# Kernel tuning notes

Measured on AMD Instinct MI355X. Metric: run time of the kernel, lower is better.

Reference implementation:

```python
"""Hybrid interleaved decoder trunk: 4 layers alternating multi-head latent attention (MLA,
DeepSeek-V3 style, decoupled rotary key) and a Griffin/Hawk recurrent block (RG-LRU), each
followed by a dense squared-ReLU MLP. Every sub-layer uses sandwich RMSNorm (pre + post);
the post-normed output is added to the residual stream.

Inputs:  x (BATCH, SEQ, D_MODEL) float32, positions (BATCH, SEQ) int32, per-layer weights.
Output:  (BATCH, SEQ, D_MODEL).
"""
import math
import jax, jax.numpy as jnp
from jax import lax

D_MODEL = 1024
BATCH = 2
SEQ = 16384
DEPTH = 4

N_MIXERS = 2
N_MLA = (DEPTH + 1) // 2
N_LRU = DEPTH // 2

MLA_HEADS = 8
QK_NOPE_DIM = 128
QK_ROPE_DIM = 64
V_HEAD_DIM = 128
Q_LORA_RANK = 384
KV_LORA_RANK = 256
ROPE_THETA = 10000.0
Q_BLOCK = 128
ATTN_SCALE = 1.0 / math.sqrt(QK_NOPE_DIM + QK_ROPE_DIM)

LRU_WIDTH = D_MODEL
LRU_BLOCKS = 8
LRU_BLOCK_SIZE = LRU_WIDTH // LRU_BLOCKS
CONV_WIDTH = 4
LRU_C = 8.0

FFN_HIDDEN = 4 * D_MODEL
NORM_EPS = 1e-6


def _rmsnorm(x, g):
    x32 = x.astype(jnp.float32)
    y = x32 * lax.rsqrt(jnp.mean(x32 * x32, axis=-1, keepdims=True) + NORM_EPS)
    return (y * g.astype(jnp.float32)).astype(x.dtype)


def _rotary(x, cos, sin):
    half = x.shape[-1] // 2
    x1, x2 = x[..., :half], x[..., half:]
    return jnp.concatenate([x1 * cos - x2 * sin, x2 * cos + x1 * sin], axis=-1)


def _mla(h, positions, w_in, q_norm, kv_norm, w_uq, w_ukv, w_o):
    B, S, _ = h.shape
    H = MLA_HEADS
    proj = h @ w_in
    c_q = _rmsnorm(proj[..., :Q_LORA_RANK], q_norm)
    c_kv = _rmsnorm(proj[..., Q_LORA_RANK:Q_LORA_RANK + KV_LORA_RANK], kv_norm)
    k_rope = proj[..., Q_LORA_RANK + KV_LORA_RANK:]
    q = (c_q @ w_uq).reshape(B, S, H, QK_NOPE_DIM + QK_ROPE_DIM)
    q_nope, q_rope = q[..., :QK_NOPE_DIM], q[..., QK_NOPE_DIM:]
    kv = (c_kv @ w_ukv).reshape(B, S, H, QK_NOPE_DIM + V_HEAD_DIM)
    k_nope, v = kv[..., :QK_NOPE_DIM], kv[..., QK_NOPE_DIM:]

    inv_freq = ROPE_THETA ** (-jnp.arange(0, QK_ROPE_DIM, 2, dtype=jnp.float32) / QK_ROPE_DIM)
    ang = positions.astype(jnp.float32)[..., None] * inv_freq
    cos, sin = jnp.cos(ang).astype(h.dtype), jnp.sin(ang).astype(h.dtype)
    q_rope = _rotary(q_rope, cos[:, :, None, :], sin[:, :, None, :])
    k_rope = _rotary(k_rope, cos, sin)

    nqb = S // Q_BLOCK
    qn_b = q_nope.reshape(B, nqb, Q_BLOCK, H, QK_NOPE_DIM).transpose(1, 0, 2, 3, 4)
    qr_b = q_rope.reshape(B, nqb, Q_BLOCK, H, QK_ROPE_DIM).transpose(1, 0, 2, 3, 4)
    kpos = jnp.arange(S)

    def attend(args):
        qn, qr, blk = args
        s = (jnp.einsum('bqhd,bkhd->bhqk', qn, k_nope)
             + jnp.einsum('bqhr,bkr->bhqk', qr, k_rope)).astype(jnp.float32) * ATTN_SCALE
        qpos = blk * Q_BLOCK + jnp.arange(Q_BLOCK)
        s = jnp.where(kpos[None, :] <= qpos[:, None], s, -jnp.inf)
        p = jax.nn.softmax(s, axis=-1).astype(v.dtype)
        return jnp.einsum('bhqk,bkhd->bqhd', p, v)

    o = lax.map(attend, (qn_b, qr_b, jnp.arange(nqb)))
    o = o.transpose(1, 0, 2, 3, 4).reshape(B, S, H * V_HEAD_DIM)
    return o @ w_o


def _rglru_block(h, w_in, conv_w, conv_b, w_a, b_a, w_x, b_x, lam, w_out):
    B, S, _ = h.shape
    proj = h @ w_in
    gate = jax.nn.gelu(proj[..., :LRU_WIDTH], approximate=True)
    rec = proj[..., LRU_WIDTH:]
    xp = jnp.pad(rec, ((0, 0), (CONV_WIDTH - 1, 0), (0, 0)))
    xc = conv_b + sum(xp[:, k:k + S] * conv_w[k] for k in range(CONV_WIDTH))
    xc32 = xc.astype(jnp.float32)
    xb = xc32.reshape(B, S, LRU_BLOCKS, LRU_BLOCK_SIZE)
    r = jax.nn.sigmoid(jnp.einsum('bsnc,ncd->bsnd', xb, w_a.astype(jnp.float32)).reshape(B, S, LRU_WIDTH)
                       + b_a.astype(jnp.float32))
    i = jax.nn.sigmoid(jnp.einsum('bsnc,ncd->bsnd', xb, w_x.astype(jnp.float32)).reshape(B, S, LRU_WIDTH)
                       + b_x.astype(jnp.float32))
    log_a = -LRU_C * r * jax.nn.softplus(-lam.astype(jnp.float32))
    a = jnp.exp(log_a)
    b = jnp.sqrt(-jnp.expm1(2.0 * log_a)) * (i * xc32)

    def combine(left, right):
        a1, b1 = left
        a2, b2 = right
        return a1 * a2, a2 * b1 + b2

    _, hs = lax.associative_scan(combine, (a, b), axis=1)
    return (gate * hs.astype(h.dtype)) @ w_out


def _sq_relu_mlp(h, w_up, w_down):
    u = jax.nn.relu(h @ w_up)
    return (u * u) @ w_down


def setup_inputs(seed: int = 0) -> dict:
    key = jax.random.key(seed)
    ks = jax.random.split(key, 24)
    f32 = jnp.float32

    def nrm(k, shape, fan_in):
        return jax.random.normal(k, shape, f32) * (fan_in ** -0.5)

    def gain(k, shape):
        return 1.0 + 0.05 * jax.random.normal(k, shape, f32)

    x = jax.random.normal(ks[0], (BATCH, SEQ, D_MODEL), f32)
    positions = jnp.broadcast_to(jnp.arange(SEQ, dtype=jnp.int32), (BATCH, SEQ))
    mla_in = Q_LORA_RANK + KV_LORA_RANK + QK_ROPE_DIM
    u = jax.random.uniform(ks[14], (N_LRU, LRU_WIDTH), f32, 0.9, 0.999)
    s0 = u ** (1.0 / LRU_C)
    lam = jnp.log(s0) - jnp.log1p(-s0)
    return {
        "x": x,
        "positions": positions,
        "mix_pre_norm": gain(ks[1], (DEPTH, D_MODEL)),
        "mix_post_norm": gain(ks[2], (DEPTH, D_MODEL)),
        "ffn_pre_norm": gain(ks[3], (DEPTH, D_MODEL)),
        "ffn_post_norm": gain(ks[4], (DEPTH, D_MODEL)),
        "mla_w_in": nrm(ks[5], (N_MLA, D_MODEL, mla_in), D_MODEL),
        "mla_q_norm": gain(ks[6], (N_MLA, Q_LORA_RANK)),
        "mla_kv_norm": gain(ks[7], (N_MLA, KV_LORA_RANK)),
        "mla_w_uq": nrm(ks[8], (N_MLA, Q_LORA_RANK, MLA_HEADS * (QK_NOPE_DIM + QK_ROPE_DIM)), Q_LORA_RANK),
        "mla_w_ukv": nrm(ks[9], (N_MLA, KV_LORA_RANK, MLA_HEADS * (QK_NOPE_DIM + V_HEAD_DIM)), KV_LORA_RANK),
        "mla_w_o": nrm(ks[10], (N_MLA, MLA_HEADS * V_HEAD_DIM, D_MODEL), MLA_HEADS * V_HEAD_DIM),
        "lru_w_in": nrm(ks[11], (N_LRU, D_MODEL, 2 * LRU_WIDTH), D_MODEL),
        "lru_conv_w": nrm(ks[12], (N_LRU, CONV_WIDTH, LRU_WIDTH), CONV_WIDTH),
        "lru_conv_b": 0.01 * jax.random.normal(ks[13], (N_LRU, LRU_WIDTH), f32),
        "lru_w_a": nrm(ks[15], (N_LRU, LRU_BLOCKS, LRU_BLOCK_SIZE, LRU_BLOCK_SIZE), LRU_BLOCK_SIZE),
        "lru_b_a": 0.01 * jax.random.normal(ks[16], (N_LRU, LRU_WIDTH), f32),
        "lru_w_x": nrm(ks[17], (N_LRU, LRU_BLOCKS, LRU_BLOCK_SIZE, LRU_BLOCK_SIZE), LRU_BLOCK_SIZE),
        "lru_b_x": 0.01 * jax.random.normal(ks[18], (N_LRU, LRU_WIDTH), f32),
        "lru_lambda": lam,
        "lru_w_out": nrm(ks[19], (N_LRU, LRU_WIDTH, D_MODEL), LRU_WIDTH),
        "ffn_w_up": nrm(ks[20], (DEPTH, D_MODEL, FFN_HIDDEN), D_MODEL),
        "ffn_w_down": nrm(ks[21], (DEPTH, FFN_HIDDEN, D_MODEL), FFN_HIDDEN),
    }


def reference(x, positions, mix_pre_norm, mix_post_norm, ffn_pre_norm, ffn_post_norm,
              mla_w_in, mla_q_norm, mla_kv_norm, mla_w_uq, mla_w_ukv, mla_w_o,
              lru_w_in, lru_conv_w, lru_conv_b, lru_w_a, lru_b_a, lru_w_x, lru_b_x,
              lru_lambda, lru_w_out, ffn_w_up, ffn_w_down):
    for layer in range(DEPTH):
        j = layer // N_MIXERS
        hn = _rmsnorm(x, mix_pre_norm[layer])
        if layer % N_MIXERS == 0:
            y = _mla(hn, positions, mla_w_in[j], mla_q_norm[j], mla_kv_norm[j],
                     mla_w_uq[j], mla_w_ukv[j], mla_w_o[j])
        else:
            y = _rglru_block(hn, lru_w_in[j], lru_conv_w[j], lru_conv_b[j], lru_w_a[j], lru_b_a[j],
                             lru_w_x[j], lru_b_x[j], lru_lambda[j], lru_w_out[j])
        x = x + _rmsnorm(y, mix_post_norm[layer])
        hn = _rmsnorm(x, ffn_pre_norm[layer])
        y = _sq_relu_mlp(hn, ffn_w_up[layer], ffn_w_down[layer])
        x = x + _rmsnorm(y, ffn_post_norm[layer])
    return x
```

## Files before the change

### kernel.hip

```cpp
#include <hip/hip_runtime.h>
#include <hip/hip_bf16.h>
#include <hip/hip_cooperative_groups.h>
#include <cstdio>
#include <cstdint>
namespace cg = cooperative_groups;

__device__ __forceinline__ float xor1f(float v)  { return __int_as_float(__builtin_amdgcn_mov_dpp(__float_as_int(v), 0xB1, 0xF, 0xF, false)); }
__device__ __forceinline__ float xor2f(float v)  { return __int_as_float(__builtin_amdgcn_mov_dpp(__float_as_int(v), 0x4E, 0xF, 0xF, false)); }
__device__ __forceinline__ float xor4f(float v)  { return __int_as_float(__builtin_amdgcn_ds_swizzle(__float_as_int(v), 0x101F)); }
__device__ __forceinline__ float xor8f(float v)  { return __int_as_float(__builtin_amdgcn_ds_swizzle(__float_as_int(v), 0x201F)); }
__device__ __forceinline__ float xor16f(float v) { return __int_as_float(__builtin_amdgcn_ds_swizzle(__float_as_int(v), 0x401F)); }
__device__ __forceinline__ float sum32f(float v) { auto rr = __builtin_amdgcn_permlane32_swap(__float_as_uint(v), __float_as_uint(v), false, false); return __uint_as_float(rr[0]) + __uint_as_float(rr[1]); }
__device__ __forceinline__ int lane_id_fresh() { int l; asm volatile("v_mbcnt_lo_u32_b32 %0, -1, 0\n\tv_mbcnt_hi_u32_b32 %0, -1, %0" : "=v"(l)); return l; }
namespace pg8 {
#define PG8_LAS __attribute__((address_space(3)))
typedef unsigned short bf16_t;
typedef short bf16x8 __attribute__((ext_vector_type(8)));
typedef float f32x4 __attribute__((ext_vector_type(4)));
typedef unsigned u32x4 __attribute__((ext_vector_type(4)));
constexpr int BM = 256, BK = 64, HALF = 128, HTB = HALF * BK * 2  , STAGE_BYTES = 8 * HTB, NXCD = 8, WGM = 8;

__host__ __device__ __forceinline__ int lds_byte(int r, int c) { const int st = (r >> 4) * 2 + (c >> 5), rr = r & 15, cc = c & 31, ob = rr * 64 + cc * 2; return st * 1024 + (ob ^ (((ob >> 9) & 1) << 5)); }
__host__ __device__ __forceinline__ void stage_rc(int b, int& R, int& C) { const int st = b / 1024, sb = b % 1024, swz = sb ^ (((sb >> 9) & 1) << 5); R = (st >> 1) * 16 + swz / 64; C = (st & 1) * 32 + (swz % 64) / 2; }
__host__ __device__ __forceinline__ int perm32(int rho) { const int n = rho >> 4, i = rho & 15; return 8 * (i >> 2) + 4 * n + (i & 3); }
// ... 4 lines not shown
struct StaticOrder {
    int nM, nN, nwg, G, c;
    __host__ __device__ void init(int M, int N, int G_, int c_) { nM = M / BM; nN = N / BM; nwg = nM * nN; G = G_; c = c_; }
    __host__ __device__ bool next(int i, Unit& u) const {
        const long L = (long)i * G + c; if (L >= nwg) return false;
        int wgid = (int)L; { const int q = nwg / NXCD, r = nwg % NXCD, xcd = wgid % NXCD, off = wgid / NXCD; wgid = (xcd < r ? xcd * (q + 1) : r * (q + 1) + (xcd - r) * q) + off; }
        const int nig = WGM * nN, gid = wgid / nig, fm = gid * WGM, gsz = (nM - fm) < WGM ? (nM - fm) : WGM;
        u.pm = fm + ((wgid % nig) % gsz); u.pn = (wgid % nig) / gsz; return true;
    }
    __device__ __forceinline__ void a_ready(const Unit&) const {}
    __device__ __forceinline__ void done(const Unit&) const {}
};

__device__ __forceinline__ unsigned cvt_pk_bf16(float lo, float hi) { unsigned r; asm volatile("v_cvt_pk_bf16_f32 %0, %1, %2" : "=v"(r) : "v"(lo), "v"(hi)); return r; }
__device__ __forceinline__ float gelu_tanh(float x) {
    const float z = 0.7978845608028654f * (x + 0.044715f * x * x * x);
    const float e = __expf(2.0f * z);
    const float th = 1.0f - 2.0f * __builtin_amdgcn_rcpf(1.0f + e);
    return 0.5f * x * (1.0f + th);
}
struct EpiB {
    static constexpr bool PERM = true, AFTER_DRAIN = false, FUSED = false;
    bf16_t* O; int ldc; int split_cols; size_t split_stride; int mode;
    __device__ __forceinline__ void operator()(const f32x4 (&acc)[2][2][4][2], const Unit& u, int wr, int wc, int fr, int fq) const {
        const int row0 = u.pm * BM + wr * 64 + fr; int colt = u.pn * BM; bf16_t* base = O; int t = 0;
        if (split_cols) { t = colt / split_cols; base += (size_t)t * split_stride; colt -= t * split_cols; }
        const int act = (mode == 1) ? 1 : ((mode == 2 && t == 0) ? 2 : 0);
        const int col0 = colt + wc * 32 + 8 * fq;
#pragma unroll
        for (int ai = 0; ai < 2; ++ai)
#pragma unroll
            for (int m = 0; m < 4; ++m) { bf16_t* rowp = base + (size_t)(row0 + ai * HALF + m * 16) * ldc + col0;
#pragma unroll
                for (int bj = 0; bj < 2; ++bj) { f32x4 v0 = acc[ai][bj][m][0], v1 = acc[ai][bj][m][1];
                    if (act == 1) {
#pragma unroll
                        for (int e = 0; e < 4; ++e) { const float a = fmaxf(v0[e], 0.f), b = fmaxf(v1[e], 0.f); v0[e] = a * a; v1[e] = b * b; } }
                    else if (act == 2) {
#pragma unroll
                        for (int e = 0; e < 4; ++e) { v0[e] = gelu_tanh(v0[e]); v1[e] = gelu_tanh(v1[e]); } }
                    u32x4 w; w.x = cvt_pk_bf16(v0[0], v0[1]); w.y = cvt_pk_bf16(v0[2], v0[3]); w.z = cvt_pk_bf16(v1[0], v1[1]); w.w = cvt_pk_bf16(v1[2], v1[3]);
                    *(u32x4*)(rowp + bj * HALF) = w; } }
    }
};
__device__ __forceinline__ float bf2f(unsigned short h) { return __uint_as_float(((unsigned)h) << 16); }
__device__ __forceinline__ float sigmoidf_(float x) { return __builtin_amdgcn_rcpf(1.0f + __expf(-x)); }
__device__ __forceinline__ float one_minus_exp(float t) { const float ser = -t * (1.0f + t * (0.5f + t * (0.16666667f + t * (0.041666668f + t * 0.008333334f)))); return t > -0.25f ? ser : 1.0f - __expf(t); }
struct EpiGate {
    static constexpr bool PERM = false, AFTER_DRAIN = false, FUSED = false;
    const bf16_t* xc; bf16_t* Aout; bf16_t* Bout; const float* b_a; const float* b_x; const float* lam;
    __device__ __forceinline__ void operator()(const f32x4 (&acc)[2][2][4][2], const Unit& u, int wr, int wc, int fr, int fq) const {
#pragma unroll
        for (int n = 0; n < 2; ++n) {
            const int ch0 = 128 * u.pn + 32 * wc + 16 * n + 4 * fq;
            const f32x4 ba = *(const f32x4*)(b_a + ch0), bx = *(const f32x4*)(b_x + ch0), lm = *(const f32x4*)(lam + ch0);
            f32x4 sp;
#pragma unroll
// ... 39 lines not shown
                    for (int n = 0; n < 2; ++n) { const f32x4 x = v[ai][bj][m][n]; s += (x[0] * x[0] + x[1] * x[1]) + (x[2] * x[2] + x[3] * x[3]); }
                s += xor16f(s); s = sum32f(s);
                if (fq == 0) P[(ai * HALF + wr * 64 + m * 16 + fr) * 4 + wc] = s;
            }
        asm volatile("s_waitcnt lgkmcnt(0)" ::: "memory"); __builtin_amdgcn_s_barrier(); asm volatile("" ::: "memory");
        const int row = wid * 32 + (lane & 31);
        if (lane < 32) { const float t = (P[row * 4 + 0] + P[row * 4 + 1]) + (P[row * 4 + 2] + P[row * 4 + 3]);
            __hip_atomic_store(xbuf + (size_t)(u.pm * BM + row) * 4 + u.pn, t, __ATOMIC_RELAXED, __HIP_MEMORY_SCOPE_AGENT); }
        asm volatile("s_waitcnt vmcnt(0)" ::: "memory");
        if (lane == 0) __hip_atomic_fetch_add(cnt + 64 * u.pm, 1u, __ATOMIC_RELAXED, __HIP_MEMORY_SCOPE_AGENT);
        if (wid == 0) { unsigned sp = 0;
            while ((unsigned)__builtin_amdgcn_readfirstlane(__hip_atomic_load(cnt + 64 * u.pm, __ATOMIC_RELAXED, __HIP_MEMORY_SCOPE_AGENT)) < target) { __builtin_amdgcn_s_sleep(2); if (++sp > (1u << 18)) break; }
            __builtin_amdgcn_fence(__ATOMIC_ACQUIRE, "agent"); }
        asm volatile("s_waitcnt vmcnt(0) lgkmcnt(0)" ::: "memory"); __builtin_amdgcn_s_barrier(); asm volatile("" ::: "memory");
        if (lane < 32) { float* slot = xbuf + (size_t)(u.pm * BM + row) * 4; float t = 0.f;
#pragma unroll
            for (int k = 0; k < 4; ++k) t += __hip_atomic_load(slot + k, __ATOMIC_RELAXED, __HIP_MEMORY_SCOPE_AGENT);
            S[row] = t; }
        asm volatile("s_waitcnt lgkmcnt(0)" ::: "memory"); __builtin_amdgcn_s_barrier(); asm volatile("" ::: "memory");
    }
};
struct EpiNormRes {
    static constexpr bool PERM = false, AFTER_DRAIN = false, FUSED = true;
    bf16_t* hn; float* rs; float* out; const float* gprev; const float* gpost; const float* gpre; RowStats st1, st2; PG8_LAS unsigned char* xl;
    __device__ __forceinline__ void fused(f32x4 (&acc)[2][2][4][2], const Unit& u, int wr, int wc, int fr, int fq, int wid, int lane) const {
        typedef unsigned u32x2v __attribute__((ext_vector_type(2)));
        const PG8_LAS float* S = (const PG8_LAS float*)(xl + 4096);
        const int col0 = u.pn * BM + wc * 32 + 4 * fq;
        st1.run(acc, u, wr, wc, fr, fq, xl, wid, lane);
#pragma unroll
        for (int ai = 0; ai < 2; ++ai)
#pragma unroll
            for (int m = 0; m < 4; ++m) { const int r = ai * HALF + wr * 64 + m * 16 + fr; const float rstd = rsqrtf(S[r] * (1.0f / 1024.0f) + 1e-6f); const size_t off = (size_t)(u.pm * BM + r) * 1024 + col0;
                const float rsc = rs[u.pm * BM + r];
#pragma unroll
                for (int bj = 0; bj < 2; ++bj)
#pragma unroll
                    for (int n = 0; n < 2; ++n) { const u32x2v hw = *(const u32x2v*)(hn + off + bj * HALF + n * 16);
                        const f32x4 gp = *(const f32x4*)(gprev + col0 + bj * HALF + n * 16); const f32x4 gv = *(const f32x4*)(gpost + col0 + bj * HALF + n * 16);
                        f32x4 xs; xs[0] = __uint_as_float(hw.x << 16) * __builtin_amdgcn_rcpf(gp[0]); xs[1] = __uint_as_float(hw.x & 0xffff0000u) * __builtin_amdgcn_rcpf(gp[1]);
                        xs[2] = __uint_as_float(hw.y << 16) * __builtin_amdgcn_rcpf(gp[2]); xs[3] = __uint_as_float(hw.y & 0xffff0000u) * __builtin_amdgcn_rcpf(gp[3]);
                        acc[ai][bj][m][n] = xs * rsc + (acc[ai][bj][m][n] * rstd) * gv; }
                asm volatile("" : "+v"(acc[ai][0][m][0]), "+v"(acc[ai][0][m][1]), "+v"(acc[ai][1][m][0]), "+v"(acc[ai][1][m][1]));
                if (m & 1) asm volatile("" ::: "memory"); }
        if (gpre) {
            st2.run(acc, u, wr, wc, fr, fq, xl, wid, lane);
#pragma unroll
            for (int ai = 0; ai < 2; ++ai)
#pragma unroll
                for (int m = 0; m < 4; ++m) { const int r = ai * HALF + wr * 64 + m * 16 + fr; const float ms = S[r] * (1.0f / 1024.0f) + 1e-6f; const float rstd = rsqrtf(ms); const size_t off = (size_t)(u.pm * BM + r) * 1024 + col0;
                    if (u.pn == 0 && wc == 0 && fq == 0) rs[u.pm * BM + r] = ms * rstd;
#pragma unroll
                    for (int bj = 0; bj < 2; ++bj)
#pragma unroll
                        for (int n = 0; n < 2; ++n) { const f32x4 x1 = acc[ai][bj][m][n];
                            const f32x4 gv = *(const f32x4*)(gpre + col0 + bj * HALF + n * 16); const f32x4 o = (x1 * rstd) * gv;
                            u32x2v w; w.x = cvt_pk_bf16(o[0], o[1]); w.y = cvt_pk_bf16(o[2], o[3]); *(u32x2v*)(hn + off + bj * HALF + n * 16) = w; }
                    asm volatile("" ::: "memory"); }
        } else {
#pragma unroll
            for (int ai = 0; ai < 2; ++ai)
#pragma unroll
                for (int m = 0; m < 4; ++m) { const int r = ai * HALF + wr * 64 + m * 16 + fr; const size_t off = (size_t)(u.pm * BM + r) * 1024 + col0;
#pragma unroll
                    for (int bj = 0; bj < 2; ++bj)
#pragma unroll
                        for (int n = 0; n < 2; ++n) *(f32x4*)(out + off + bj * HALF + n * 16) = acc[ai][bj][m][n]; }
        }
    }
};

template <class Epi, class Sched, bool ALIGN_EPI>
__device__ __forceinline__ void gemm_phase(PG8_LAS unsigned char* lds, const Gemm g, const Sched& S, const Epi& E, int tid0) {
    int tid_ = tid0; asm volatile("" : "+v"(tid_));
    const int tid = tid_, wid = __builtin_amdgcn_readfirstlane(tid >> 6), lane = tid & 63, wr = wid >> 2, wc = wid & 3, fr = lane & 15, fq = lane >> 4;
    const int K = g.K, nt = K / BK;
    unsigned voffA[2], voffB[2];
#pragma unroll
    for (int i = 0; i < 2; ++i) { int R, C; stage_rc(tid * 16 + i * 8192, R, C); const int Rb = Epi::PERM ? ((R & ~31) + perm32(R & 31)) : R;
        voffA[i] = (unsigned)(R * g.lda + C) * 2u; voffB[i] = (unsigned)(Rb * g.ldb + C) * 2u; }
    const size_t kstep = (size_t)(BK * 2);
// ... 394 lines not shown
#ifndef PROBE_THIN_REPS
#define PROBE_THIN_REPS 1
#endif
#ifndef PROBE_PRO_REPS
#define PROBE_PRO_REPS 1
#endif
#ifndef PROBE_GEMM_REPS
#define PROBE_GEMM_REPS 1
#endif
namespace mk {
typedef unsigned short u16;
typedef float f32x4 __attribute__((ext_vector_type(4)));
constexpr int M = 32768, D = 1024, SEQ = 16384;
constexpr float EPS = 1e-6f;
constexpr size_t MB = (size_t)1 << 20;
__host__ __device__ constexpr size_t WT_MLA(int j) { return (size_t)j * 6 * MB; }
__host__ __device__ constexpr size_t WT_LRU(int j) { return 12 * MB + (size_t)j * 8 * MB; }
__host__ __device__ constexpr size_t WT_FFN(int l) { return 28 * MB + (size_t)l * 16 * MB; }
constexpr size_t OFF_UQ = 3 * MB / 2, OFF_UKV = 11 * MB / 4, OFF_WO = 15 * MB / 4, OFF_GT = 4 * MB, OFF_LOUT = 5 * MB, OFF_DOWN = 8 * MB;
constexpr size_t WS_COS = 96 * MB, WS_SIN = 100 * MB, WS_SA = 104 * MB, WS_SB = 105 * MB;
constexpr size_t WS_HN = 112 * MB, WS_Y = 176 * MB, WS_U = 240 * MB, WS_END = 496 * MB;
constexpr size_t U_PROJ = 64 * MB, U_CQ = 112 * MB, U_CKV = 136 * MB, U_KR = 152 * MB, U_Q = 160 * MB, U_O = 64 * MB;
constexpr size_t U_GATE = 0, U_XC = 64 * MB, U_REC = 128 * MB, U_LA = 128 * MB, U_B = 192 * MB;
constexpr size_t WS_RS = 108 * MB;
constexpr int SCAN_L = 128, SCAN_NC = SEQ / SCAN_L;

__device__ __forceinline__ unsigned f2bf(float f) { unsigned u = __float_as_uint(f); return (u + 0x7fffu + ((u >> 16) & 1u)) >> 16; }
__device__ __forceinline__ unsigned pk2(float lo, float hi) { return f2bf(lo) | (f2bf(hi) << 16); }
__device__ __forceinline__ float bflo(unsigned w) { return __uint_as_float(w << 16); }
__device__ __forceinline__ float bfhi(unsigned w) { return __uint_as_float(w & 0xffff0000u); }
__device__ __forceinline__ float bf1(u16 h) { return __uint_as_float(((unsigned)h) << 16); }
__device__ __forceinline__ float wave_sum(float v) {
    v += xor1f(v); v += xor2f(v); v += xor4f(v); v += xor8f(v); v += xor16f(v);
    return sum32f(v);
}
__device__ __forceinline__ void transpose_item(const float* W, int ldw, u16* WT, int ldt, int nblk, float* scr, int item, int lane) {
    const int kb = item / nblk, nb = item % nblk, k0 = 64 * kb, n0 = 32 * nb;
#pragma unroll
    for (int i = 0; i < 8; ++i) { const int kk = 8 * i + (lane >> 3); const f32x4 v = *(const f32x4*)(W + (size_t)(k0 + kk) * ldw + n0 + (lane & 7) * 4);
        float* s = scr + kk * 33 + (lane & 7) * 4; s[0] = v.x; s[1] = v.y; s[2] = v.z; s[3] = v.w; }
    asm volatile("s_waitcnt lgkmcnt(0)" ::: "memory");
    const int c = lane & 7;
#pragma unroll
    for (int j = 0; j < 4; ++j) { const int n = (lane >> 3) + 8 * j; const float* s = scr + (8 * c) * 33 + n;
        uint4 o; o.x = pk2(s[0 * 33], s[1 * 33]); o.y = pk2(s[2 * 33], s[3 * 33]); o.z = pk2(s[4 * 33], s[5 * 33]); o.w = pk2(s[6 * 33], s[7 * 33]);
        *(uint4*)(WT + (size_t)(n0 + n) * ldt + k0 + 8 * c) = o; }
// ... 30 lines not shown
    f32x4 gp[4], gq[4];
#pragma unroll
    for (int j = 0; j < 4; ++j) { gp[j] = gpost ? *(const f32x4*)(gpost + j * 256 + lane * 4) : (f32x4){0.f, 0.f, 0.f, 0.f}; gq[j] = gpre ? *(const f32x4*)(gpre + j * 256 + lane * 4) : (f32x4){0.f, 0.f, 0.f, 0.f}; }
    for (int row = gw; row < M; row += NGW) {
        f32x4 xv[4];
#pragma unroll
        for (int j = 0; j < 4; ++j) xv[j] = *(const f32x4*)(xin + (size_t)row * D + j * 256 + lane * 4);
        if (y) {
            f32x4 yv[4]; float ss = 0.f;
#pragma unroll
            for (int j = 0; j < 4; ++j) { const uint2 w = *(const uint2*)(y + (size_t)row * D + j * 256 + lane * 4);
                yv[j] = (f32x4){bflo(w.x), bfhi(w.x), bflo(w.y), bfhi(w.y)}; ss += (yv[j].x * yv[j].x + yv[j].y * yv[j].y) + (yv[j].z * yv[j].z + yv[j].w * yv[j].w); }
            const float r = rsqrtf(wave_sum(ss) * (1.f / D) + EPS);
#pragma unroll
            for (int j = 0; j < 4; ++j) xv[j] = xv[j] + (yv[j] * r) * gp[j];
        }
        if (xout) {
#pragma unroll
        for (int j = 0; j < 4; ++j) *(f32x4*)(xout + (size_t)row * D + j * 256 + lane * 4) = xv[j]; }
        if (gpre) {
            float s2 = 0.f;
#pragma unroll
            for (int j = 0; j < 4; ++j) s2 += (xv[j].x * xv[j].x + xv[j].y * xv[j].y) + (xv[j].z * xv[j].z + xv[j].w * xv[j].w);
            const float ms2 = wave_sum(s2) * (1.f / D) + EPS; const float r2 = rsqrtf(ms2);
            if (rs && lane == 0) rs[row] = ms2 * r2;
#pragma unroll
            for (int j = 0; j < 4; ++j) { const f32x4 h = (xv[j] * r2) * gq[j]; uint2 w; w.x = pk2(h.x, h.y); w.y = pk2(h.z, h.w);
                *(uint2*)(hn + (size_t)row * D + j * 256 + lane * 4) = w; }
        }
    }
}
__device__ __forceinline__ void qkvnorm(const u16* proj, u16* cq, u16* ckv, u16* kr, const float* qn, const float* kvn, const float* ctab, const float* stab, int gw, int NGW, int lane) {
    float gq[6], gk[4];
#pragma unroll
    for (int j = 0; j < 6; ++j) gq[j] = qn[lane + 64 * j];
#pragma unroll
    for (int j = 0; j < 4; ++j) gk[j] = kvn[lane + 64 * j];
    for (int row = gw; row < M; row += NGW) {
        const u16* pr = proj + (size_t)row * 768;
        float a[6], b[4], s1 = 0.f, s2 = 0.f;
#pragma unroll
        for (int j = 0; j < 6; ++j) { a[j] = bf1(pr[lane + 64 * j]); s1 += a[j] * a[j]; }
#pragma unroll
        for (int j = 0; j < 4; ++j) { b[j] = bf1(pr[384 + lane + 64 * j]); s2 += b[j] * b[j]; }
        const float x1 = bf1(pr[640 + (lane & 31)]), x2 = bf1(pr[672 + (lane & 31)]);
        const float r1 = rsqrtf(wave_sum(s1) * (1.f / 384.f) + EPS), r2 = rsqrtf(wave_sum(s2) * (1.f / 256.f) + EPS);
#pragma unroll
        for (int j = 0; j < 6; ++j) cq[(size_t)row * 384 + lane + 64 * j] = (u16)f2bf(a[j] * r1 * gq[j]);
#pragma unroll
        for (int j = 0; j < 4; ++j) ckv[(size_t)row * 256 + lane + 64 * j] = (u16)f2bf(b[j] * r2 * gk[j]);
        const float c = ctab[(size_t)row * 32 + (lane & 31)], s = stab[(size_t)row * 32 + (lane & 31)];
        kr[(size_t)row * 64 + lane] = (u16)f2bf(lane < 32 ? x1 * c - x2 * s : x2 * c + x1 * s);
    }
}
__device__ __forceinline__ void qrope(u16* q, const float* ctab, const float* stab, int gw, int NGW, int lane) {
    for (int row = gw; row < M; row += NGW) {
        u16* qr = q + (size_t)row * 1536; const int i = lane & 31;
        const float c = ctab[(size_t)row * 32 + i], s = stab[(size_t)row * 32 + i];
#pragma unroll
        for (int j = 0; j < 4; ++j) { const int h = 2 * j + (lane >> 5); u16* pp = qr + h * 192 + 128 + i;
            const float x1 = bf1(pp[0]), x2 = bf1(pp[32]);
            pp[0] = (u16)f2bf(x1 * c - x2 * s); pp[32] = (u16)f2bf(x2 * c + x1 * s); }
    }
}
__device__ __forceinline__ void conv_phase(const u16* rec, u16* xc, const float* cw, const float* cb, int gtid, int NGT) {
    for (int idx = gtid; idx < M * 128; idx += NGT) {
        const int row = idx >> 7, c0 = (idx & 127) * 8, s = row & (SEQ - 1);
        float acc[8];
// ... 20 lines not shown
            for (int u = 0; u < 16; ++u) { aw[u] = A[base + (size_t)(t0 + u) * D]; bw[u] = B[base + (size_t)(t0 + u) * D]; }
#pragma unroll
            for (int u = 0; u < 16; ++u) { const float a = __expf(bf1(aw[u])); h = a * h + bf1(bw[u]); P *= a; }
        }
        SA[((size_t)b * SCAN_NC + c) * D + ch] = P; SB[((size_t)b * SCAN_NC + c) * D + ch] = h;
    }
}
__device__ __forceinline__ void scanC(const u16* A, const u16* B, const float* SA, const float* SB, const u16* gate, u16* hg, int tid) {
    for (int item = blockIdx.x; item < 2 * SCAN_NC * 2; item += gridDim.x) {
        const int half = item & 1, c = (item >> 1) % SCAN_NC, b = item / (2 * SCAN_NC), ch = half * 512 + tid;
        const size_t base = ((size_t)b * SEQ + (size_t)c * SCAN_L) * D + ch;
        float h = 0.f;
        for (int cc = 0; cc < c; ++cc) { const size_t so = ((size_t)b * SCAN_NC + cc) * D + ch; h = SA[so] * h + SB[so]; }
        for (int t0 = 0; t0 < SCAN_L; t0 += 16) {
            u16 aw[16], bw[16], gv[16];
#pragma unroll
            for (int u = 0; u < 16; ++u) { aw[u] = A[base + (size_t)(t0 + u) * D]; bw[u] = B[base + (size_t)(t0 + u) * D]; gv[u] = gate[base + (size_t)(t0 + u) * D]; }
#pragma unroll
            for (int u = 0; u < 16; ++u) { h = __expf(bf1(aw[u])) * h + bf1(bw[u]); hg[base + (size_t)(t0 + u) * D] = (u16)f2bf(bf1(gv[u]) * h); }
        }
    }
}

constexpr int LDS_MAIN = att::LDS_BYTES > pg8::STAGE_BYTES ? att::LDS_BYTES : pg8::STAGE_BYTES, LDS_BYTES = LDS_MAIN + 16;
constexpr size_t WS_BAR = 106 * MB;
constexpr size_t WS_CNT1 = WS_BAR + 16384, WS_CNT2 = WS_BAR + 49152, CTL_BYTES = 81920, WS_XS1 = 107 * MB, WS_XS2 = 107 * MB + MB / 2;
constexpr int XL_OFF = 131072;
static_assert(XL_OFF + 8192 <= LDS_MAIN && XCD_BAR_WORDS * 4 <= 16384 && att::LDS_BYTES <= LDS_MAIN && pg8::STAGE_BYTES <= LDS_MAIN && LDS_BYTES <= 160 * 1024, "LDS map");

__global__ void __launch_bounds__(512, 2) fwd_mega(Params p_arg) {
    extern __shared__ __attribute__((aligned(16))) unsigned char lds[];
    cg::grid_group grid = cg::this_grid();
    (void)p_arg;
    volatile __attribute__((address_space(3))) unsigned* bst = (volatile __attribute__((address_space(3))) unsigned*)((__attribute__((address_space(3))) unsigned char*)lds + LDS_MAIN);
    if (threadIdx.x < 4) bst[threadIdx.x] = 0u;
    __syncthreads();
    const int wave_s = __builtin_amdgcn_readfirstlane(threadIdx.x >> 6);
    const unsigned bar_x = xb::xb_xcc_id();
    (void)xb::xcd_barrier_post((unsigned*)(p_arg.ws + WS_BAR), bst);
#define GRID_BAR() do { unsigned bx_ = bar_x; asm volatile("" : "+s"(bx_)); xb::XcdBarrier bb_; bb_.bar = (unsigned*)(ws + WS_BAR); bb_.x = bx_; bb_.st = bst; xb::xcd_barrier(bb_, tid == 0); } while (0)
    typedef const __attribute__((address_space(4))) Params* KParams;
    KParams pp = (KParams)__builtin_amdgcn_kernarg_segment_ptr();
#define FRESH() int tid_ = wave_s * 64 + lane_id_fresh(); asm volatile("" : "+v"(tid_)); asm volatile("" : "+s"(pp)); const __attribute__((address_space(4))) Params& p = *pp; \
    const int tid = tid_, lane = tid & 63, wave = __builtin_amdgcn_readfirstlane(tid >> 6); \
    const int G = gridDim.x, gw = blockIdx.x * 8 + wave, NGW = G * 8, gtid = blockIdx.x * 512 + tid, NGT = G * 512; \
    unsigned char* ws = p.ws; float* x = p.out; u16* hn = (u16*)(ws + WS_HN); u16* ybuf = (u16*)(ws + WS_Y); unsigned char* U = ws + WS_U; \
    float* ctab = (float*)(ws + WS_COS); float* stab = (float*)(ws + WS_SIN); float* SA = (float*)(ws + WS_SA); float* SB = (float*)(ws + WS_SB); \
    (void)lane; (void)wave; (void)gw; (void)NGW; (void)gtid; (void)NGT; (void)x; (void)hn; (void)ybuf; (void)U; (void)ctab; (void)stab; (void)SA; (void)SB;
    {
    FRESH();

    for (int prep = 0; prep < PROBE_PRO_REPS; ++prep) {
    prologue_weights(p, (float*)lds + wave * (64 * 33), gw, NGW, lane);
    for (int i = gtid; i < 2 * 2048 * 16; i += NGT) { const int j = i >> 15, row = (i >> 4) & 2047, chn = i & 15, n = row >> 8;
        *(uint4*)((u16*)(ws + WT_LRU(j) + OFF_GT) + (size_t)row * 256 + 128 * ((n & 1) ^ 1) + chn * 8) = make_uint4(0u, 0u, 0u, 0u); }
    { const int* pos = (const int*)p.in[I_POS];
      for (int i = gtid; i < M * 32; i += NGT) { const int row = i >> 5, f = i & 31;
        const float inv = __builtin_amdgcn_exp2f(-(float)f * (13.287712379549449f / 32.f));
        const float ang = (float)pos[row] * inv;
        double rev = (double)ang * 0.15915494309189535; rev -= __builtin_rint(rev);
        ctab[i] = __builtin_amdgcn_cosf((float)rev); stab[i] = __builtin_amdgcn_sinf((float)rev); } }
    rowop(nullptr, p.in[I_X], nullptr, hn, (float*)(ws + WS_RS), nullptr, p.in[I_MIXPRE], gw, NGW, lane);
    }
    if (ws == nullptr) grid.sync();
    GRID_BAR();
    }

#pragma nounroll
    for (int layer = 0; layer < 4; ++layer) {
#pragma nounroll
        for (int op = 0; op < 10; ++op) {
            FRESH();
            const int j = layer >> 1; const bool lru = (layer & 1) != 0;
            const u16* wtm = (const u16*)(ws + WT_MLA(j)); const u16* wtl = (const u16*)(ws + WT_LRU(j)); const u16* wtf = (const u16*)(ws + WT_FFN(layer));
            int gk = 0;
            pg8::Gemm g{}; pg8::EpiB E{};
            if (op == 6 || op == 9) continue;
            const float* gprev = p.in[op == 5 ? I_MIXPRE : I_FFNPRE] + layer * D;
            const float* gpost = p.in[op == 5 ? I_MIXPOST : I_FFNPOST] + layer * D;
            const float* gpre = op == 5 ? p.in[I_FFNPRE] + layer * D : (layer < 3 ? p.in[I_MIXPRE] + (layer + 1) * D : nullptr);
            if (op == 7) { gk = 1; g = pg8::Gemm{hn, wtf, M, 4096, 1024, 1024, 1024, 0}; E = pg8::EpiB{(u16*)U, 4096, 0, 0, 1}; }
            else if (op == 8) { gk = 3; g = pg8::Gemm{(const u16*)U, wtf + OFF_DOWN / 2, M, 1024, 4096, 4096, 4096, 0}; }
            else if (!lru) {
                u16* proj = (u16*)(U + U_PROJ); u16* cq = (u16*)(U + U_CQ); u16* ckv = (u16*)(U + U_CKV); u16* kr = (u16*)(U + U_KR); u16* q = (u16*)(U + U_Q); u16* o = (u16*)(U + U_O); u16* kv = ybuf;
                if (op == 0) { gk = 1; g = pg8::Gemm{hn, wtm, M, 768, 1024, 1024, 1024, 0}; E = pg8::EpiB{proj, 768, 0, 0, 0}; }
                else if (op == 1) for (int rep = 0; rep < PROBE_THIN_REPS; ++rep) qkvnorm(proj, cq, ckv, kr, p.in[I_MLA_QN] + j * 384, p.in[I_MLA_KVN] + j * 256, ctab, stab, gw, NGW, lane);
                else if (op == 2) { gk = 1; g = pg8::Gemm{cq, wtm + OFF_UQ / 2, M, 1536, 384, 384, 384, 0}; E = pg8::EpiB{q, 1536, 0, 0, 0}; }
                else if (op == 3) { gk = 1; g = pg8::Gemm{ckv, wtm + OFF_UKV / 2, M, 2048, 256, 256, 256, 0}; E = pg8::EpiB{kv, 2048, 0, 0, 0}; }
                else if (op == 4) { const att::Tensors T{q, kv, kr, o, ctab, stab}; for (int rep = 0; rep < PROBE_ATT_REPS; ++rep) att::attn_phase((char*)lds, T, tid); }
                else { gk = 3; g = pg8::Gemm{o, wtm + OFF_WO / 2, M, 1024, 1024, 1024, 1024, 0}; }
            } else {
                u16* gate = (u16*)(U + U_GATE); u16* xc = (u16*)(U + U_XC); u16* rec = (u16*)(U + U_REC); u16* Bb = (u16*)(U + U_B); u16* Ab = (u16*)(U + U_LA); u16* hg = xc;
                if (op == 0) { gk = 1; g = pg8::Gemm{hn, wtl, M, 2048, 1024, 1024, 1024, 0}; E = pg8::EpiB{gate, 1024, 1024, (size_t)(U_REC - U_GATE) / 2, 2}; }
                else if (op == 1) for (int rep = 0; rep < PROBE_THIN_REPS; ++rep) conv_phase(rec, xc, p.in[I_LRU_CW] + j * 4 * D, p.in[I_LRU_CB] + j * D, gtid, NGT);
                else if (op == 2) { gk = 2; g = pg8::Gemm{xc, wtl + OFF_GT / 2, M, 2048, 256, 1024, 256, 512}; }
                else if (op == 3) for (int rep = 0; rep < PROBE_THIN_REPS; ++rep) scanA(Ab, Bb, SA, SB, tid);
                else if (op == 4) for (int rep = 0; rep < PROBE_THIN_REPS; ++rep) scanC(Ab, Bb, SA, SB, gate, hg, tid);
                else { gk = 3; g = pg8::Gemm{hg, wtl + OFF_LOUT / 2, M, 1024, 1024, 1024, 1024, 0}; }
            }
            for (int rep = 0; rep < PROBE_GEMM_REPS; ++rep)
            if (gk == 1) { pg8::StaticOrder S; S.init(g.M, g.N, G, (int)blockIdx.x);
                pg8::gemm_phase<pg8::EpiB, pg8::StaticOrder, true>((PG8_LAS unsigned char*)lds, g, S, E, tid); }
            else if (gk == 2) { pg8::StaticOrder S; S.init(g.M, g.N, G, (int)blockIdx.x);
                const pg8::EpiGate EG{(const u16*)(U + U_XC), (u16*)(U + U_LA), (u16*)(U + U_B), p.in[I_LRU_BA] + j * D, p.in[I_LRU_BX] + j * D, p.in[I_LRU_LAM] + j * D};
                pg8::gemm_phase<pg8::EpiGate, pg8::StaticOrder, true>((PG8_LAS unsigned char*)lds, g, S, EG, tid); }
            else if (gk == 3) { pg8::StaticOrder S; S.init(g.M, g.N, G, (int)blockIdx.x);
                const unsigned target = 32u * (unsigned)(layer * 2 + (op == 8 ? 2 : 1));
                const pg8::RowStats st1{(float*)(ws + WS_XS1), (unsigned*)(ws + WS_CNT1), target}, st2{(float*)(ws + WS_XS2), (unsigned*)(ws + WS_CNT2), target};
                const pg8::EpiNormRes EN{hn, (float*)(ws + WS_RS), x, gprev, gpost, gpre, st1, st2, (PG8_LAS unsigned char*)lds + XL_OFF};
                pg8::gemm_phase<pg8::EpiNormRes, pg8::StaticOrder, true>((PG8_LAS unsigned char*)lds, g, S, EN, tid); }
            if (!(layer == 3 && op == 8) && !(!lru && op == 2)) { for (int rep = 0; rep < PROBE_SYNC_REPS; ++rep) GRID_BAR(); }
        }
    }
}
}

extern "C" void kernel_launch(void* const* d_in, const int* in_sizes, int n_in, void* d_out, int out_size, void* d_ws, size_t ws_size, hipStream_t stream) {
    static int grid = 0;
    if (grid == 0) {
        if (n_in != 23 || in_sizes[0] != mk::M * mk::D || out_size != mk::M * mk::D || ws_size < mk::WS_END) {
            fprintf(stderr, "kernel_launch: unexpected shapes (n_in %d, in0 %d, out %d, ws %zu); nothing launched\n", n_in, n_in > 0 ? in_sizes[0] : -1, out_size, ws_size); grid = -1; return; }
        int dev = 0, cus = 0, per_cu = 0;
        (void)hipGetDevice(&dev); (void)hipDeviceGetAttribute(&cus, hipDeviceAttributeMultiprocessorCount, dev);
        if (hipFuncSetAttribute((const void*)mk::fwd_mega, hipFuncAttributeMaxDynamicSharedMemorySize, mk::LDS_BYTES) != hipSuccess) { fprintf(stderr, "kernel_launch: hipFuncSetAttribute failed\n"); grid = -1; return; }
        if (hipOccupancyMaxActiveBlocksPerMultiprocessor(&per_cu, (const void*)mk::fwd_mega, 512, mk::LDS_BYTES) != hipSuccess || per_cu < 1) { fprintf(stderr, "kernel_launch: occupancy query says %d blocks per CU\n", per_cu); per_cu = 1; }
        (void)hipGetLastError();
        grid = cus > 0 ? cus : 256;
    }
    if (grid < 0) return;
    mk::Params p{};
    for (int i = 0; i < 23; ++i) p.in[i] = (const float*)d_in[i];
    p.out = (float*)d_out; p.ws = (unsigned char*)d_ws;
// ... 6 lines not shown
```

Baseline: 7.546 ms.

## Defer next-norm row statistics to consumers, removing second cross-block reduction wait

The fused norm-residual epilogue no longer waits on a second cross-workgroup row-sum barrier (st2) before writing the pre-normed activation. Instead it writes unnormalised partial row sums of squares per column tile, and the consumer kernels (the next GEMM epilogue, qkvnorm, the following EpiNormRes) apply the rsqrt scale. This removes one spin-wait synchronization per fused epilogue. In exchange, the hn buffer is stored unnormalised in bf16, which can change rounding, and consumers must reload the partials. LDS grows by 8 KB for the partial scratch.

```diff
diff --git a/kernel.hip b/kernel.hip
--- a/kernel.hip
+++ b/kernel.hip
@@ -50,6 +50,7 @@
 struct EpiB {
     static constexpr bool PERM = true, AFTER_DRAIN = false, FUSED = false;
     bf16_t* O; int ldc; int split_cols; size_t split_stride; int mode;
+    const float* rss;
     __device__ __forceinline__ void operator()(const f32x4 (&acc)[2][2][4][2], const Unit& u, int wr, int wc, int fr, int fq) const {
         const int row0 = u.pm * BM + wr * 64 + fr; int colt = u.pn * BM; bf16_t* base = O; int t = 0;
         if (split_cols) { t = colt / split_cols; base += (size_t)t * split_stride; colt -= t * split_cols; }
@@ -59,8 +60,9 @@
         for (int ai = 0; ai < 2; ++ai)
 #pragma unroll
             for (int m = 0; m < 4; ++m) { bf16_t* rowp = base + (size_t)(row0 + ai * HALF + m * 16) * ldc + col0;
-#pragma unroll
-                for (int bj = 0; bj < 2; ++bj) { f32x4 v0 = acc[ai][bj][m][0], v1 = acc[ai][bj][m][1];
+                float rsc = 1.0f; if (rss) { const f32x4 pp = *(const f32x4*)(rss + (size_t)(row0 + ai * HALF + m * 16) * 4); rsc = rsqrtf(((pp[0] + pp[1]) + (pp[2] + pp[3])) * (1.0f / 1024.0f) + 1e-6f); }
+#pragma unroll
+                for (int bj = 0; bj < 2; ++bj) { f32x4 v0 = acc[ai][bj][m][0] * rsc, v1 = acc[ai][bj][m][1] * rsc;
                     if (act == 1) {
 #pragma unroll
                         for (int e = 0; e < 4; ++e) { const float a = fmaxf(v0[e], 0.f), b = fmaxf(v1[e], 0.f); v0[e] = a * a; v1[e] = b * b; } }
@@ -146,17 +148,20 @@
 };
 struct EpiNormRes {
     static constexpr bool PERM = false, AFTER_DRAIN = false, FUSED = true;
-    bf16_t* hn; float* rs; float* out; const float* gprev; const float* gpost; const float* gpre; RowStats st1, st2; PG8_LAS unsigned char* xl;
+    bf16_t* hn; float* xs2; float* out; const float* gprev; const float* gpost; const float* gpre; RowStats st1; PG8_LAS unsigned char* xl;
+    const float* s_in;
     __device__ __forceinline__ void fused(f32x4 (&acc)[2][2][4][2], const Unit& u, int wr, int wc, int fr, int fq, int wid, int lane) const {
         typedef unsigned u32x2v __attribute__((ext_vector_type(2)));
+        PG8_LAS float* P = (PG8_LAS float*)xl;
         const PG8_LAS float* S = (const PG8_LAS float*)(xl + 4096);
         const int col0 = u.pn * BM + wc * 32 + 4 * fq;
         st1.run(acc, u, wr, wc, fr, fq, xl, wid, lane);
 #pragma unroll
         for (int ai = 0; ai < 2; ++ai)
 #pragma unroll
-            for (int m = 0; m < 4; ++m) { const int r = ai * HALF + wr * 64 + m * 16 + fr; const float rstd = rsqrtf(S[r] * (1.0f / 1024.0f) + 1e-6f); const size_t off = (size_t)(u.pm * BM + r) * 1024 + col0;
-                const float rsc = rs[u.pm * BM + r];
+            for (int m = 0; m < 4; ++m) { const int r = ai * HALF + wr * 64 + m * 16 + fr; float rstd = rsqrtf(S[r] * (1.0f / 1024.0f) + 1e-6f); const size_t off = (size_t)(u.pm * BM + r) * 1024 + col0;
+                if (s_in) { const f32x4 pp = *(const f32x4*)(s_in + (size_t)(u.pm * BM + r) * 4); const float s2 = __builtin_amdgcn_rcpf(((pp[0] + pp[1]) + (pp[2] + pp[3])) * (1.0f / 1024.0f) + 1e-6f);
+                    rstd = rsqrtf(S[r] * (1.0f / 1024.0f) * s2 * s2 + 1e-6f) * s2; }
 #pragma unroll
                 for (int bj = 0; bj < 2; ++bj)
 #pragma unroll
@@ -164,23 +169,36 @@
                         const f32x4 gp = *(const f32x4*)(gprev + col0 + bj * HALF + n * 16); const f32x4 gv = *(const f32x4*)(gpost + col0 + bj * HALF + n * 16);
                         f32x4 xs; xs[0] = __uint_as_float(hw.x << 16) * __builtin_amdgcn_rcpf(gp[0]); xs[1] = __uint_as_float(hw.x & 0xffff0000u) * __builtin_amdgcn_rcpf(gp[1]);
                         xs[2] = __uint_as_float(hw.y << 16) * __builtin_amdgcn_rcpf(gp[2]); xs[3] = __uint_as_float(hw.y & 0xffff0000u) * __builtin_amdgcn_rcpf(gp[3]);
-                        acc[ai][bj][m][n] = xs * rsc + (acc[ai][bj][m][n] * rstd) * gv; }
+                        acc[ai][bj][m][n] = xs + (acc[ai][bj][m][n] * rstd) * gv; }
                 asm volatile("" : "+v"(acc[ai][0][m][0]), "+v"(acc[ai][0][m][1]), "+v"(acc[ai][1][m][0]), "+v"(acc[ai][1][m][1]));
                 if (m & 1) asm volatile("" ::: "memory"); }
         if (gpre) {
-            st2.run(acc, u, wr, wc, fr, fq, xl, wid, lane);
 #pragma unroll
             for (int ai = 0; ai < 2; ++ai)
 #pragma unroll
-                for (int m = 0; m < 4; ++m) { const int r = ai * HALF + wr * 64 + m * 16 + fr; const float ms = S[r] * (1.0f / 1024.0f) + 1e-6f; const float rstd = rsqrtf(ms); const size_t off = (size_t)(u.pm * BM + r) * 1024 + col0;
-                    if (u.pn == 0 && wc == 0 && fq == 0) rs[u.pm * BM + r] = ms * rstd;
+                for (int m = 0; m < 4; ++m) {
+                    float s = 0.f;
 #pragma unroll
                     for (int bj = 0; bj < 2; ++bj)
 #pragma unroll
-                        for (int n = 0; n < 2; ++n) { const f32x4 x1 = acc[ai][bj][m][n];
-                            const f32x4 gv = *(const f32x4*)(gpre + col0 + bj * HALF + n * 16); const f32x4 o = (x1 * rstd) * gv;
+                        for (int n = 0; n < 2; ++n) { const f32x4 x = acc[ai][bj][m][n]; s += (x[0] * x[0] + x[1] * x[1]) + (x[2] * x[2] + x[3] * x[3]); }
+                    s += xor16f(s); s = sum32f(s);
+                    if (fq == 0) P[(ai * HALF + wr * 64 + m * 16 + fr) * 4 + wc] = s;
+                }
+            asm volatile("s_waitcnt lgkmcnt(0)" ::: "memory"); __builtin_amdgcn_s_barrier(); asm volatile("" ::: "memory");
+            { const int row = wid * 32 + (lane & 31);
+              if (lane < 32) xs2[(size_t)(u.pm * BM + row) * 4 + u.pn] = (P[row * 4 + 0] + P[row * 4 + 1]) + (P[row * 4 + 2] + P[row * 4 + 3]); }
+#pragma unroll
+            for (int ai = 0; ai < 2; ++ai)
+#pragma unroll
+                for (int m = 0; m < 4; ++m) { const int r = ai * HALF + wr * 64 + m * 16 + fr; const size_t off = (size_t)(u.pm * BM + r) * 1024 + col0;
+#pragma unroll
+                    for (int bj = 0; bj < 2; ++bj)
+#pragma unroll
+                        for (int n = 0; n < 2; ++n) { const f32x4 gv = *(const f32x4*)(gpre + col0 + bj * HALF + n * 16); const f32x4 o = acc[ai][bj][m][n] * gv;
                             u32x2v w; w.x = cvt_pk_bf16(o[0], o[1]); w.y = cvt_pk_bf16(o[2], o[3]); *(u32x2v*)(hn + off + bj * HALF + n * 16) = w; }
                     asm volatile("" ::: "memory"); }
+            asm volatile("s_waitcnt lgkmcnt(0)" ::: "memory"); __builtin_amdgcn_s_barrier(); asm volatile("" ::: "memory");
         } else {
 #pragma unroll
             for (int ai = 0; ai < 2; ++ai)
@@ -621,6 +639,7 @@
 constexpr size_t WS_HN = 112 * MB, WS_Y = 176 * MB, WS_U = 240 * MB, WS_END = 496 * MB;
 constexpr size_t U_PROJ = 64 * MB, U_CQ = 112 * MB, U_CKV = 136 * MB, U_KR = 152 * MB, U_Q = 160 * MB, U_O = 64 * MB;
 constexpr size_t U_GATE = 0, U_XC = 64 * MB, U_REC = 128 * MB, U_LA = 128 * MB, U_B = 192 * MB;
+constexpr size_t WS_XSA = 108 * MB, WS_XSB = 109 * MB;
 constexpr size_t WS_RS = 108 * MB;
 constexpr int SCAN_L = 128, SCAN_NC = SEQ / SCAN_L;
 
@@ -697,15 +716,15 @@
             float s2 = 0.f;
 #pragma unroll
             for (int j = 0; j < 4; ++j) s2 += (xv[j].x * xv[j].x + xv[j].y * xv[j].y) + (xv[j].z * xv[j].z + xv[j].w * xv[j].w);
-            const float ms2 = wave_sum(s2) * (1.f / D) + EPS; const float r2 = rsqrtf(ms2);
-            if (rs && lane == 0) rs[row] = ms2 * r2;
+            const float tot2 = wave_sum(s2); const float r2 = 1.0f;
+            if (rs && lane < 4) rs[(size_t)row * 4 + lane] = lane == 0 ? tot2 : 0.f;
 #pragma unroll
             for (int j = 0; j < 4; ++j) { const f32x4 h = (xv[j] * r2) * gq[j]; uint2 w; w.x = pk2(h.x, h.y); w.y = pk2(h.z, h.w);
                 *(uint2*)(hn + (size_t)row * D + j * 256 + lane * 4) = w; }
         }
     }
 }
-__device__ __forceinline__ void qkvnorm(const u16* proj, u16* cq, u16* ckv, u16* kr, const float* qn, const float* kvn, const float* ctab, const float* stab, int gw, int NGW, int lane) {
+__device__ __forceinline__ void qkvnorm(const u16* proj, u16* cq, u16* ckv, u16* kr, const float* qn, const float* kvn, const float* ctab, const float* stab, const float* rss, int gw, int NGW, int lane) {
     float gq[6], gk[4];
 #pragma unroll
     for (int j = 0; j < 6; ++j) gq[j] = qn[lane + 64 * j];
@@ -713,12 +732,13 @@
     for (int j = 0; j < 4; ++j) gk[j] = kvn[lane + 64 * j];
     for (int row = gw; row < M; row += NGW) {
         const u16* pr = proj + (size_t)row * 768;
+        const f32x4 pp = *(const f32x4*)(rss + (size_t)row * 4); const float rsc = rsqrtf(((pp[0] + pp[1]) + (pp[2] + pp[3])) * (1.f / D) + EPS);
         float a[6], b[4], s1 = 0.f, s2 = 0.f;
 #pragma unroll
-        for (int j = 0; j < 6; ++j) { a[j] = bf1(pr[lane + 64 * j]); s1 += a[j] * a[j]; }
-#pragma unroll
-        for (int j = 0; j < 4; ++j) { b[j] = bf1(pr[384 + lane + 64 * j]); s2 += b[j] * b[j]; }
-        const float x1 = bf1(pr[640 + (lane & 31)]), x2 = bf1(pr[672 + (lane & 31)]);
+        for (int j = 0; j < 6; ++j) { a[j] = bf1(pr[lane + 64 * j]) * rsc; s1 += a[j] * a[j]; }
+#pragma unroll
+        for (int j = 0; j < 4; ++j) { b[j] = bf1(pr[384 + lane + 64 * j]) * rsc; s2 += b[j] * b[j]; }
+        const float x1 = bf1(pr[640 + (lane & 31)]) * rsc, x2 = bf1(pr[672 + (lane & 31)]) * rsc;
         const float r1 = rsqrtf(wave_sum(s1) * (1.f / 384.f) + EPS), r2 = rsqrtf(wave_sum(s2) * (1.f / 256.f) + EPS);
 #pragma unroll
         for (int j = 0; j < 6; ++j) cq[(size_t)row * 384 + lane + 64 * j] = (u16)f2bf(a[j] * r1 * gq[j]);
@@ -785,7 +805,7 @@
     }
 }
 
-constexpr int LDS_MAIN = att::LDS_BYTES > pg8::STAGE_BYTES ? att::LDS_BYTES : pg8::STAGE_BYTES, LDS_BYTES = LDS_MAIN + 16;
+constexpr int LDS_GEMM = pg8::STAGE_BYTES + 8192, LDS_MAIN = att::LDS_BYTES > LDS_GEMM ? att::LDS_BYTES : LDS_GEMM, LDS_BYTES = LDS_MAIN + 16;
 constexpr size_t WS_BAR = 106 * MB;
 constexpr size_t WS_CNT1 = WS_BAR + 16384, WS_CNT2 = WS_BAR + 49152, CTL_BYTES = 81920, WS_XS1 = 107 * MB, WS_XS2 = 107 * MB + MB / 2;
 constexpr int XL_OFF = 131072;
@@ -823,7 +843,7 @@
         const float ang = (float)pos[row] * inv;
         double rev = (double)ang * 0.15915494309189535; rev -= __builtin_rint(rev);
         ctab[i] = __builtin_amdgcn_cosf((float)rev); stab[i] = __builtin_amdgcn_sinf((float)rev); } }
-    rowop(nullptr, p.in[I_X], nullptr, hn, (float*)(ws + WS_RS), nullptr, p.in[I_MIXPRE], gw, NGW, lane);
+    rowop(nullptr, p.in[I_X], nullptr, hn, (float*)(ws + WS_XSB), nullptr, p.in[I_MIXPRE], gw, NGW, lane);
     }
     if (ws == nullptr) grid.sync();
     GRID_BAR();
@@ -842,19 +862,19 @@
             const float* gprev = p.in[op == 5 ? I_MIXPRE : I_FFNPRE] + layer * D;
             const float* gpost = p.in[op == 5 ? I_MIXPOST : I_FFNPOST] + layer * D;
             const float* gpre = op == 5 ? p.in[I_FFNPRE] + layer * D : (layer < 3 ? p.in[I_MIXPRE] + (layer + 1) * D : nullptr);
-            if (op == 7) { gk = 1; g = pg8::Gemm{hn, wtf, M, 4096, 1024, 1024, 1024, 0}; E = pg8::EpiB{(u16*)U, 4096, 0, 0, 1}; }
+            if (op == 7) { gk = 1; g = pg8::Gemm{hn, wtf, M, 4096, 1024, 1024, 1024, 0}; E = pg8::EpiB{(u16*)U, 4096, 0, 0, 1, nullptr}; }
             else if (op == 8) { gk = 3; g = pg8::Gemm{(const u16*)U, wtf + OFF_DOWN / 2, M, 1024, 4096, 4096, 4096, 0}; }
             else if (!lru) {
                 u16* proj = (u16*)(U + U_PROJ); u16* cq = (u16*)(U + U_CQ); u16* ckv = (u16*)(U + U_CKV); u16* kr = (u16*)(U + U_KR); u16* q = (u16*)(U + U_Q); u16* o = (u16*)(U + U_O); u16* kv = ybuf;
-                if (op == 0) { gk = 1; g = pg8::Gemm{hn, wtm, M, 768, 1024, 1024, 1024, 0}; E = pg8::EpiB{proj, 768, 0, 0, 0}; }
-                else if (op == 1) for (int rep = 0; rep < PROBE_THIN_REPS; ++rep) qkvnorm(proj, cq, ckv, kr, p.in[I_MLA_QN] + j * 384, p.in[I_MLA_KVN] + j * 256, ctab, stab, gw, NGW, lane);
-                else if (op == 2) { gk = 1; g = pg8::Gemm{cq, wtm + OFF_UQ / 2, M, 1536, 384, 384, 384, 0}; E = pg8::EpiB{q, 1536, 0, 0, 0}; }
-                else if (op == 3) { gk = 1; g = pg8::Gemm{ckv, wtm + OFF_UKV / 2, M, 2048, 256, 256, 256, 0}; E = pg8::EpiB{kv, 2048, 0, 0, 0}; }
+                if (op == 0) { gk = 1; g = pg8::Gemm{hn, wtm, M, 768, 1024, 1024, 1024, 0}; E = pg8::EpiB{proj, 768, 0, 0, 0, nullptr}; }
+                else if (op == 1) for (int rep = 0; rep < PROBE_THIN_REPS; ++rep) qkvnorm(proj, cq, ckv, kr, p.in[I_MLA_QN] + j * 384, p.in[I_MLA_KVN] + j * 256, ctab, stab, (const float*)(ws + WS_XSB), gw, NGW, lane);
+                else if (op == 2) { gk = 1; g = pg8::Gemm{cq, wtm + OFF_UQ / 2, M, 1536, 384, 384, 384, 0}; E = pg8::EpiB{q, 1536, 0, 0, 0, nullptr}; }
+                else if (op == 3) { gk = 1; g = pg8::Gemm{ckv, wtm + OFF_UKV / 2, M, 2048, 256, 256, 256, 0}; E = pg8::EpiB{kv, 2048, 0, 0, 0, nullptr}; }
                 else if (op == 4) { const att::Tensors T{q, kv, kr, o, ctab, stab}; for (int rep = 0; rep < PROBE_ATT_REPS; ++rep) att::attn_phase((char*)lds, T, tid); }
                 else { gk = 3; g = pg8::Gemm{o, wtm + OFF_WO / 2, M, 1024, 1024, 1024, 1024, 0}; }
             } else {
                 u16* gate = (u16*)(U + U_GATE); u16* xc = (u16*)(U + U_XC); u16* rec = (u16*)(U + U_REC); u16* Bb = (u16*)(U + U_B); u16* Ab = (u16*)(U + U_LA); u16* hg = xc;
-                if (op == 0) { gk = 1; g = pg8::Gemm{hn, wtl, M, 2048, 1024, 1024, 1024, 0}; E = pg8::EpiB{gate, 1024, 1024, (size_t)(U_REC - U_GATE) / 2, 2}; }
+                if (op == 0) { gk = 1; g = pg8::Gemm{hn, wtl, M, 2048, 1024, 1024, 1024, 0}; E = pg8::EpiB{gate, 1024, 1024, (size_t)(U_REC - U_GATE) / 2, 2, (const float*)(ws + WS_XSB)}; }
                 else if (op == 1) for (int rep = 0; rep < PROBE_THIN_REPS; ++rep) conv_phase(rec, xc, p.in[I_LRU_CW] + j * 4 * D, p.in[I_LRU_CB] + j * D, gtid, NGT);
                 else if (op == 2) { gk = 2; g = pg8::Gemm{xc, wtl + OFF_GT / 2, M, 2048, 256, 1024, 256, 512}; }
                 else if (op == 3) for (int rep = 0; rep < PROBE_THIN_REPS; ++rep) scanA(Ab, Bb, SA, SB, tid);
@@ -869,8 +889,8 @@
                 pg8::gemm_phase<pg8::EpiGate, pg8::StaticOrder, true>((PG8_LAS unsigned char*)lds, g, S, EG, tid); }
             else if (gk == 3) { pg8::StaticOrder S; S.init(g.M, g.N, G, (int)blockIdx.x);
                 const unsigned target = 32u * (unsigned)(layer * 2 + (op == 8 ? 2 : 1));
-                const pg8::RowStats st1{(float*)(ws + WS_XS1), (unsigned*)(ws + WS_CNT1), target}, st2{(float*)(ws + WS_XS2), (unsigned*)(ws + WS_CNT2), target};
-                const pg8::EpiNormRes EN{hn, (float*)(ws + WS_RS), x, gprev, gpost, gpre, st1, st2, (PG8_LAS unsigned char*)lds + XL_OFF};
+                const pg8::RowStats st1{(float*)(ws + WS_XS1), (unsigned*)(ws + WS_CNT1), target};
+                const pg8::EpiNormRes EN{hn, (float*)(ws + (op == 8 ? WS_XSB : WS_XSA)), x, gprev, gpost, gpre, st1, (PG8_LAS unsigned char*)lds + XL_OFF, op == 8 ? (const float*)(ws + WS_XSA) : nullptr};
                 pg8::gemm_phase<pg8::EpiNormRes, pg8::StaticOrder, true>((PG8_LAS unsigned char*)lds, g, S, EN, tid); }
             if (!(layer == 3 && op == 8) && !(!lru && op == 2)) { for (int rep = 0; rep < PROBE_SYNC_REPS; ++rep) GRID_BAR(); }
         }
```

Result: no change. 7.537 ms (-0.1%).
